# Kernel optimization log

Measured on AMD Instinct MI355X. Metric: run time of the kernel, lower is better.

Reference implementation:

```python
import jax, jax.numpy as jnp
from jax import lax
import numpy as np

D_MODEL = 1024
BATCH = 2
SEQ = 8192
DEPTH = 1
DEC_BATCH = 8
DEC_SEQ = 32
PAST_LEN = 4096

CHUNK = 64
Q_BLOCK = 128
H_A = 8
NOPE = 64
ROPE = 32
DV = 64
Q_RANK = 384
KV_RANK = 256
ROPE_BASE = 10000.0
H_B = 8
D_HB = 64
D_FF = 2816
CONV_W = 3
EPS = 1e-6
NEG = -1e30
MLA_SCALE = (NOPE + ROPE) ** -0.5
SB_SCALE = D_HB ** -0.5
IN_SPLITS = [int(v) for v in np.cumsum([Q_RANK, KV_RANK, ROPE, H_B * D_HB, H_B * D_HB, H_B * D_HB, D_MODEL])]
N_IN = Q_RANK + KV_RANK + ROPE + 3 * H_B * D_HB + 2 * D_MODEL


def rms_norm(x, g):
    xf = x.astype(jnp.float32)
    y = xf * lax.rsqrt(jnp.mean(xf * xf, axis=-1, keepdims=True) + EPS)
    return (y * g.astype(jnp.float32)).astype(x.dtype)


def rope_tables(pos, dtype):
    inv = ROPE_BASE ** (-jnp.arange(0, ROPE, 2, dtype=jnp.float32) / ROPE)
    ang = pos.astype(jnp.float32)[:, None] * inv[None, :]
    return jnp.cos(ang).astype(dtype), jnp.sin(ang).astype(dtype)


def apply_rope(x, cos, sin):
    x1, x2 = x[..., :ROPE // 2], x[..., ROPE // 2:]
    return jnp.concatenate([x1 * cos - x2 * sin, x2 * cos + x1 * sin], axis=-1)


def mixer_inputs(h, pos, w_in, g_q_lat, w_uq, g_kv_lat):
    B, T, _ = h.shape
    p = h @ w_in
    q_lat, c_kv, k_r, q_b, k_b, v_b, g_a, g_b = jnp.split(p, IN_SPLITS, axis=-1)
    q = (rms_norm(q_lat, g_q_lat) @ w_uq).reshape(B, T, H_A, NOPE + ROPE)
    cos, sin = rope_tables(pos, h.dtype)
    q_nope = q[..., :NOPE]
    q_rope = apply_rope(q[..., NOPE:], cos[:, None, :], sin[:, None, :])
    k_rope = apply_rope(k_r, cos, sin)
    c_kv = rms_norm(c_kv, g_kv_lat)
    shp = (B, T, H_B, D_HB)
    return (q_nope, q_rope, c_kv, k_rope, q_b.reshape(shp), k_b.reshape(shp), v_b.reshape(shp),
            jax.nn.sigmoid(g_a), jax.nn.sigmoid(g_b))


def expand_latent(c_kv, w_uk, w_uv):
    B, S, _ = c_kv.shape
    return (c_kv @ w_uk).reshape(B, S, H_A, NOPE), (c_kv @ w_uv).reshape(B, S, H_A, DV)


def mla_attend(q_nope, q_rope, qpos, k_nope, k_rope, v, kpos):
    s = (jnp.einsum('bqhd,bshd->bhqs', q_nope, k_nope)
         + jnp.einsum('bqhr,bsr->bhqs', q_rope, k_rope)).astype(jnp.float32) * MLA_SCALE
    mask = (kpos[None, :] // CHUNK) <= (qpos[:, None] // CHUNK)
    p = jax.nn.softmax(jnp.where(mask, s, NEG), axis=-1)
    return jnp.einsum('bhqs,bshd->bqhd', p.astype(v.dtype), v)


def sb_attend(q, qpos, k, v, kpos):
    z = jnp.einsum('bqhd,bshd->bhqs', q, k).astype(jnp.float32) * SB_SCALE
    mask = kpos[None, :] < qpos[:, None]
    sp = jnp.where(mask, jax.nn.softplus(z), 0.0)
    later = lax.cumsum(sp, axis=3, reverse=True) - sp
    a = jnp.where(mask, jnp.exp(jax.nn.log_sigmoid(z) - later), 0.0)
    return jnp.einsum('bhqs,bshd->bqhd', a.astype(v.dtype), v)


def sweep_query_blocks(attend, qs, qpos, kvs, kpos):
    B, T = qs[0].shape[:2]
    nb = T // Q_BLOCK
    qs_b = tuple(jnp.moveaxis(q.reshape((B, nb, Q_BLOCK) + q.shape[2:]), 1, 0) for q in qs)
    qpos_b = qpos.reshape(nb, Q_BLOCK)

    def body(args):
        return attend(*args[:-1], args[-1], *kvs, kpos)

    out = lax.map(body, qs_b + (qpos_b,))
    return jnp.moveaxis(out, 0, 1).reshape((B, T) + out.shape[3:])


def conv_ffn(h, conv_state, w_up, conv_w, conv_b, w_down):
    T = h.shape[1]
    u = h @ w_up
    u_ext = jnp.concatenate([conv_state, u], axis=1)
    y = conv_b
    for i in range(CONV_W):
        y = y + conv_w[i] * u_ext[:, i:i + T]
    a, b = jnp.split(y, 2, axis=-1)
    return (jax.nn.gelu(a, approximate=True) * b) @ w_down, u_ext[:, T:]


def encoder_layer(x, c, pos, past, w_ada, b_ada, g_pre_mix, g_post_mix, g_pre_ffn, g_post_ffn,
                  w_in, g_q_lat, w_uq, g_kv_lat, w_uk, w_uv, w_proj_a, w_proj_b, w_out,
                  w_up, conv_w, conv_b, w_down):
    B, T, _ = x.shape
    ada = jax.nn.silu(c) @ w_ada + b_ada
    sh1, sc1, gt1, sh2, sc2, gt2 = [a[:, None, :] for a in jnp.split(ada, 6, axis=-1)]
    h = rms_norm(x, g_pre_mix) * (1 + sc1) + sh1
    q_nope, q_rope, c_kv, k_rope, q_b, k_b, v_b, g_a, g_b = mixer_inputs(h, pos, w_in, g_q_lat, w_uq, g_kv_lat)
    if past is None:
        k_nope, v_a = expand_latent(c_kv, w_uk, w_uv)
        o_a = sweep_query_blocks(mla_attend, (q_nope, q_rope), pos, (k_nope, k_rope, v_a), pos)
        o_b = sweep_query_blocks(sb_attend, (q_b,), pos, (k_b, v_b), pos)
        conv_state = jnp.zeros((B, CONV_W - 1, 2 * D_FF), x.dtype)
    else:
        past_ckv, past_krope, past_k, past_v, conv_state = past
        kpos = jnp.arange(past_ckv.shape[1] + T, dtype=jnp.int32)
        k_nope, v_a = expand_latent(jnp.concatenate([past_ckv, c_kv], axis=1), w_uk, w_uv)
        o_a = mla_attend(q_nope, q_rope, pos, k_nope, jnp.concatenate([past_krope, k_rope], axis=1), v_a, kpos)
        o_b = sb_attend(q_b, pos, jnp.concatenate([past_k, k_b], axis=1),
                        jnp.concatenate([past_v, v_b], axis=1), kpos)
    merged = (g_a * (o_a.reshape(B, T, H_A * DV) @ w_proj_a)
              + g_b * (o_b.reshape(B, T, H_B * D_HB) @ w_proj_b))
    x = x + gt1 * rms_norm(merged @ w_out, g_post_mix)
    h2 = rms_norm(x, g_pre_ffn) * (1 + sc2) + sh2
    f, new_conv = conv_ffn(h2, conv_state, w_up, conv_w, conv_b, w_down)
    x = x + gt2 * rms_norm(f, g_post_ffn)
    return x, (c_kv, k_rope, k_b, v_b, new_conv)


def setup_inputs(seed: int = 0) -> dict:
    key = jax.random.key(seed)
    ks = iter(jax.random.split(key, 40))
    nrm = lambda shape, s=1.0: jax.random.normal(next(ks), shape, jnp.float32) * s
    gain = lambda n: 1.0 + nrm((DEPTH, n), 0.05)
    L = DEPTH
    return {
        "x_prompt": nrm((BATCH, SEQ, D_MODEL)),
        "x_sample": nrm((DEC_BATCH, DEC_SEQ, D_MODEL)),
        "cache_mla_ckv": nrm((L, DEC_BATCH, PAST_LEN, KV_RANK)),
        "cache_mla_krope": nrm((L, DEC_BATCH, PAST_LEN, ROPE)),
        "cache_sb_k": nrm((L, DEC_BATCH, PAST_LEN, H_B, D_HB)),
        "cache_sb_v": nrm((L, DEC_BATCH, PAST_LEN, H_B, D_HB)),
        "state_ffn_conv": nrm((L, DEC_BATCH, CONV_W - 1, 2 * D_FF)),
        "c_prompt": nrm((BATCH, D_MODEL)),
        "c_sample": nrm((DEC_BATCH, D_MODEL)),
        "w_ada": nrm((L, D_MODEL, 6 * D_MODEL), D_MODEL ** -0.5),
        "b_ada": nrm((L, 6 * D_MODEL), 0.01),
        "g_pre_mix": gain(D_MODEL),
        "g_post_mix": gain(D_MODEL),
        "g_pre_ffn": gain(D_MODEL),
        "g_post_ffn": gain(D_MODEL),
        "w_in": nrm((L, D_MODEL, N_IN), D_MODEL ** -0.5),
        "g_q_lat": gain(Q_RANK),
        "w_uq": nrm((L, Q_RANK, H_A * (NOPE + ROPE)), Q_RANK ** -0.5),
        "g_kv_lat": gain(KV_RANK),
        "w_uk": nrm((L, KV_RANK, H_A * NOPE), KV_RANK ** -0.5),
        "w_uv": nrm((L, KV_RANK, H_A * DV), KV_RANK ** -0.5),
        "w_proj_a": nrm((L, H_A * DV, D_MODEL), (H_A * DV) ** -0.5),
        "w_proj_b": nrm((L, H_B * D_HB, D_MODEL), (H_B * D_HB) ** -0.5),
        "w_out": nrm((L, D_MODEL, D_MODEL), D_MODEL ** -0.5),
        "w_up": nrm((L, D_MODEL, 2 * D_FF), D_MODEL ** -0.5),
        "conv_w": nrm((L, CONV_W, 2 * D_FF), CONV_W ** -0.5),
        "conv_b": nrm((L, 2 * D_FF), 0.01),
        "w_down": nrm((L, D_FF, D_MODEL), D_FF ** -0.5),
    }


def reference(x_prompt, x_sample, cache_mla_ckv, cache_mla_krope, cache_sb_k, cache_sb_v, state_ffn_conv,
              c_prompt, c_sample, w_ada, b_ada, g_pre_mix, g_post_mix, g_pre_ffn, g_post_ffn,
              w_in, g_q_lat, w_uq, g_kv_lat, w_uk, w_uv, w_proj_a, w_proj_b, w_out,
              w_up, conv_w, conv_b, w_down):
    past_len = cache_mla_ckv.shape[2]
    pos_p = jnp.arange(x_prompt.shape[1], dtype=jnp.int32)
    pos_s = past_len + jnp.arange(x_sample.shape[1], dtype=jnp.int32)
    xp, xs = x_prompt, x_sample
    st_p = [[] for _ in range(5)]
    st_s = [[] for _ in range(5)]
    for l in range(DEPTH):
        w = (w_ada[l], b_ada[l], g_pre_mix[l], g_post_mix[l], g_pre_ffn[l], g_post_ffn[l],
             w_in[l], g_q_lat[l], w_uq[l], g_kv_lat[l], w_uk[l], w_uv[l], w_proj_a[l], w_proj_b[l], w_out[l],
             w_up[l], conv_w[l], conv_b[l], w_down[l])
        xp, sp = encoder_layer(xp, c_prompt, pos_p, None, *w)
        past = (cache_mla_ckv[l], cache_mla_krope[l], cache_sb_k[l], cache_sb_v[l], state_ffn_conv[l])
        xs, ss = encoder_layer(xs, c_sample, pos_s, past, *w)
        for i in range(5):
            st_p[i].append(sp[i])
            st_s[i].append(ss[i])
    p_ckv, p_kr, p_k, p_v, p_conv = [jnp.stack(a, axis=0) for a in st_p]
    s_ckv, s_kr, s_k, s_v, s_conv = [jnp.stack(a, axis=0) for a in st_s]
    return (xp, xs, p_ckv, p_kr, p_k, p_v, p_conv, s_ckv, s_kr, s_k, s_v, s_conv)
```

## Files before the change

### kernel.hip

```cpp
#include <hip/hip_runtime.h>
#include <hip/hip_cooperative_groups.h>
#include <stdint.h>
#include <stdio.h>
#include <string.h>
namespace cg = cooperative_groups;

typedef unsigned short bf16_t;
typedef short bf16x8 __attribute__((ext_vector_type(8)));
typedef short s16x4 __attribute__((ext_vector_type(4)));
typedef float f32x2 __attribute__((ext_vector_type(2)));
typedef float f32x4 __attribute__((ext_vector_type(4)));
typedef float f32x16 __attribute__((ext_vector_type(16)));
typedef unsigned u32x2 __attribute__((ext_vector_type(2)));
typedef unsigned u32x4 __attribute__((ext_vector_type(4)));
typedef __bf16 bf2_t __attribute__((ext_vector_type(2)));
#define DI __device__ __forceinline__

constexpr int DM = 1024, TP = 8192, MP = 16384, MS = 256, MT = 16640, PAST = 4096, SKEYS = 4128, SKP = 4160;
constexpr int KVROWS = MP + 8 * SKEYS;
constexpr int KVROWS_PAD = KVROWS + 64;
constexpr int DFF = 2816, DFF2 = 5632;
constexpr float EPS = 1e-6f;
constexpr float LOG2E = 1.4426950408889634f, LN2 = 0.6931471805599453f;
constexpr int NTHREADS = 512;
constexpr int LDS_BYTES = 131072 + 8192;
constexpr long O_Y = 0, O_CKV_P = 17039360, O_KR_P = 21233664, O_SBK_P = 21757952, O_SBV_P = 30146560, O_CONV_P = 38535168,
               O_CKV_S = 38557696, O_KR_S = 38623232, O_SBK_S = 38631424, O_SBV_S = 38762496, O_CONV_S = 38893568;

struct TJob { const float* src; const float* kscale; bf16_t* dst; int lds, coff, ldd, Klen, Nlen, zero, tile0, pad; };
constexpr int NTJ = 22;

struct Params {
    const float *x_p, *x_s, *c_ckv, *c_kr, *c_sbk, *c_sbv, *c_conv, *c_p, *c_s;
    const float *w_ada, *b_ada, *g_pre_mix, *g_post_mix, *g_pre_ffn, *g_post_ffn, *g_kv, *conv_w, *conv_b;
    float* out;
    bf16_t *WupT, *WdownT, *WinT, *WgT, *WuqT, *WukvT, *WpaT, *WpbT, *WoutT;
    float* ropeT; float* ada; unsigned* ctr; unsigned* bar;
    bf16_t *h, *o, *qlat, *latent, *krope, *kb, *vbT_p, *vbT_s, *qb, *q, *kva, *vaT_p, *vaT_s, *gates, *merged, *m2, *h2, *u, *g, *f;
    TJob tj[NTJ]; int ntj_tiles; int phase_lo, phase_hi, pad0;
};

#define LAS __attribute__((address_space(3)))
typedef const Params __attribute__((address_space(4))) * KP;
DI KP kparams() { KP p = (KP)__builtin_amdgcn_kernarg_segment_ptr(); asm volatile("" : "+s"(p)); return p; }
DI int otid() { int t = threadIdx.x; asm volatile("" : "+v"(t)); return t; }
DI int obid() { int b = blockIdx.x; asm volatile("" : "+s"(b)); return b; }
DI int ogrid() { int g = gridDim.x; asm volatile("" : "+s"(g)); return g; }
DI unsigned pk2(float a, float b) { f32x2 f = {a, b}; bf2_t r = __builtin_convertvector(f, bf2_t); return __builtin_bit_cast(unsigned, r); }
DI float bf_lo(unsigned u) { return __uint_as_float(u << 16); }
DI float bf_hi(unsigned u) { return __uint_as_float(u & 0xffff0000u); }
DI int kvrow_of(int row) { if (row < MP) return row; const int r = row - MP; return MP + (r >> 5) * SKEYS + PAST + (r & 31); }
DI int pos_of(int row) { return row < MP ? (row & (TP - 1)) : PAST + ((row - MP) & 31); }
DI int ada_b(int row) { return row < MP ? (row >> 13) : 2 + ((row - MP) >> 5); }
DI float sigmoidf_(float x) { return 1.0f / (1.0f + __expf(-x)); }

constexpr int BM = 256, BK = 64, HALF = 128, HT = HALF * BK;
DI int lds_byte(int r, int c) { int st = (r >> 4) * 2 + (c >> 5), rr = r & 15, cc = c & 31, ob = rr * 64 + cc * 2; return st * 1024 + (ob ^ (((ob >> 9) & 1) << 5)); }
DI void stage_rc(int b, int& R, int& C) { int st = b / 1024, sb = b % 1024, swz = sb ^ (((sb >> 9) & 1) << 5); R = (st >> 1) * 16 + swz / 64; C = (st & 1) * 32 + (swz % 64) / 2; }

enum { E_INPROJ = 0, E_GATE, E_UQ, E_UKV, E_PROJA, E_PROJB, E_PLAIN, E_UP };
struct GemmDesc { const bf16_t* A; const bf16_t* Bt; bf16_t* C; int lda, ldb, ldc, K, nM, nN, epi, start; };

constexpr int HTB = HT * 2;
#define SA(b, h) (((b) * 2 + (h)) * HTB)
#define SB(b, h) ((4 + (b) * 2 + (h)) * HTB)
#define STAGE(bufoff, gbase, voff) do { _Pragma("unroll") for (int _i = 0; _i < 2; ++_i) \
    __builtin_amdgcn_global_load_lds((const unsigned*)((const char*)(gbase) + (voff)[_i]), (LAS unsigned*)(ldsl + (bufoff) + ldsw + _i * 8192), 16, 0, 0); } while (0)
#define LDA(dst, b, h) do { _Pragma("unroll") for (int m = 0; m < 4; ++m) _Pragma("unroll") for (int k = 0; k < 2; ++k) dst[m][k] = *(const LAS bf16x8*)(ldsl + SA(b, h) + aoff + m * 2048 + k * 1024); } while (0)
#define LDB(dst, b, h) do { _Pragma("unroll") for (int n = 0; n < 2; ++n) _Pragma("unroll") for (int k = 0; k < 2; ++k) dst[n][k] = *(const LAS bf16x8*)(ldsl + SB(b, h) + boff + n * 2048 + k * 1024); } while (0)
#define MMA(ai, bj, At, Bt_) do { __builtin_amdgcn_s_setprio(1); _Pragma("unroll") for (int m = 0; m < 4; ++m) _Pragma("unroll") for (int n = 0; n < 2; ++n) _Pragma("unroll") for (int k = 0; k < 2; ++k) \
      acc[ai][bj][m][n] = __builtin_amdgcn_mfma_f32_16x16x32_bf16(Bt_[n][k], At[m][k], acc[ai][bj][m][n], 0, 0, 0); \
    __builtin_amdgcn_s_setprio(0); } while (0)
#define WAIT_V(n) asm volatile("s_waitcnt vmcnt(" #n ")" ::: "memory")
#define WAIT_L(n) asm volatile("s_waitcnt lgkmcnt(" #n ")" ::: "memory")
#define BAR __builtin_amdgcn_s_barrier()
#define SCHED __builtin_amdgcn_sched_barrier(0)
#define ZERO_ACC do { _Pragma("unroll") for (int a_ = 0; a_ < 2; ++a_) _Pragma("unroll") for (int b_ = 0; b_ < 2; ++b_) _Pragma("unroll") for (int m_ = 0; m_ < 4; ++m_) _Pragma("unroll") for (int n_ = 0; n_ < 2; ++n_) \
    acc[a_][b_][m_][n_] = (f32x4){0.f, 0.f, 0.f, 0.f}; } while (0)

#define EPI_ROWS for (int ai = 0; ai < 2; ++ai) for (int m = 0; m < 4; ++m, ({ asm volatile("" ::: "memory"); }))
#define EPI_COLS for (int bj = 0; bj < 2; ++bj) for (int n = 0; n < 2; ++n)

DI void store_bf4(bf16_t* p, f32x4 v) { u32x2 w; w.x = pk2(v[0], v[1]); w.y = pk2(v[2], v[3]); *(u32x2*)p = w; }

DI void gemm_run(const GemmDesc& d, char* lds) {
    LAS char* ldsl = (LAS char*)lds;
    float* xl = (float*)(lds + 131072);
    float* xp = (float*)(lds + 131072 + 4096);
    const int G = ogrid(), nun = d.nM * d.nN, first = (int)((obid() + G - (d.start % G)) % G);
    if (first >= nun) return;
    const int tid = otid(), wid = __builtin_amdgcn_readfirstlane(tid >> 6), wr = wid >> 2, wc = wid & 3;
    const unsigned lda2 = (unsigned)d.lda * 2u, ldb2 = (unsigned)d.ldb * 2u;
    unsigned voffA[2], voffB[2];
    { const int lane = tid & 63;
#pragma unroll
      for (int i = 0; i < 2; ++i) { int R, C; stage_rc(tid * 16 + i * 8192, R, C); voffA[i] = (unsigned)R * lda2 + (unsigned)C * 2u; voffB[i] = (unsigned)R * ldb2 + (unsigned)C * 2u; }
      (void)lane; }
    const size_t kstep = 128, hA = (size_t)HALF * lda2, hB = (size_t)HALF * ldb2;
    const unsigned ldsw = (unsigned)wid * 1024u;
    const int aoff = lds_byte(wr * 64 + (tid & 15), ((tid & 63) >> 4) * 8), boff = lds_byte(wc * 32 + (tid & 15), ((tid & 63) >> 4) * 8);
    const int nt = d.K / BK;
    int u = first;
    const char* cA = (const char*)d.A + (size_t)(u / d.nN) * 2 * hA; const char* cB = (const char*)d.Bt + (size_t)(u % d.nN) * 2 * hB;
    f32x4 acc[2][2][4][2];
    ZERO_ACC;
    bf16x8 At[4][2], B0[2][2], B1[2][2];
    STAGE(SB(0, 0), cB, voffB); STAGE(SA(0, 0), cA, voffA); STAGE(SB(0, 1), cB + hB, voffB); STAGE(SA(0, 1), cA + hA, voffA);
    if (wr == 1) BAR;
    WAIT_V(4); BAR;
    STAGE(SB(1, 0), cB + kstep, voffB); STAGE(SA(1, 0), cA + kstep, voffA); STAGE(SB(1, 1), cB + hB + kstep, voffB);
    WAIT_V(6); BAR;
    for (;;) {
        const int un = u + G; const bool has_next = un < nun;
        const char* nA = has_next ? (const char*)d.A + (size_t)(un / d.nN) * 2 * hA : cA; const char* nB = has_next ? (const char*)d.Bt + (size_t)(un % d.nN) * 2 * hB : cB;
        for (int t = 0; t < nt; t += 2) {
            const bool last = (t == nt - 2);
            const char* a1 = cA + (size_t)(t + 1) * kstep;
            const char* a2 = last ? nA : cA + (size_t)(t + 2) * kstep; const char* b2 = last ? nB : cB + (size_t)(t + 2) * kstep;
            const char* a3 = a2 + kstep; const char* b3 = b2 + kstep;
            LDB(B0, 0, 0); SCHED; LDA(At, 0, 0); STAGE(SA(1, 1), a1 + hA, voffA);
            WAIT_L(8); BAR; WAIT_L(0); MMA(0, 0, At, B0); BAR; SCHED;
            LDB(B1, 0, 1); STAGE(SB(0, 0), b2, voffB);
            BAR; WAIT_L(0); MMA(0, 1, At, B1); BAR;
            LDA(At, 0, 1); STAGE(SA(0, 0), a2, voffA);
            BAR; WAIT_L(0); MMA(1, 0, At, B0); BAR; SCHED;
            STAGE(SB(0, 1), b2 + hB, voffB);
            WAIT_V(6); BAR; MMA(1, 1, At, B1); BAR;
            LDB(B0, 1, 0); SCHED; LDA(At, 1, 0); STAGE(SA(0, 1), a2 + hA, voffA);
            WAIT_L(8); BAR; WAIT_L(0); MMA(0, 0, At, B0); BAR; SCHED;
            LDB(B1, 1, 1); STAGE(SB(1, 0), b3, voffB);
            BAR; WAIT_L(0); MMA(0, 1, At, B1); BAR;
            LDA(At, 1, 1); STAGE(SA(1, 0), a3, voffA);
            BAR; WAIT_L(0); MMA(1, 0, At, B0); BAR; SCHED;
            STAGE(SB(1, 1), b3 + hB, voffB);
            WAIT_V(6); BAR; MMA(1, 1, At, B1); BAR;
        }
        if (wr == 0) BAR;
        {
        const int pm = u / d.nN, pn = u % d.nN, brow = pm * BM, bcol = pn * BM;
        if (d.epi == E_UQ) {
            const int tq_ = otid(), r = tq_ >> 1, hf = tq_ & 1;
            const u32x4* src = (const u32x4*)(d.A + (long)(brow + r) * 384 + hf * 192);
            float sq = 0.f;
#pragma unroll 4
            for (int i = 0; i < 24; ++i) { u32x4 v = src[i];
                for (int e = 0; e < 4; ++e) { float a_ = bf_lo(v[e]), b_ = bf_hi(v[e]); sq += a_ * a_ + b_ * b_; } }
            sq += __shfl_xor(sq, 1);
            if (hf == 0) xl[r] = rsqrtf(sq * (1.0f / 384.0f) + EPS);
            WAIT_L(0); BAR; asm volatile("" ::: "memory");
        }
        int lane_e = threadIdx.x & 63; asm volatile("" : "+v"(lane_e));
        const int fr = lane_e & 15, fq = lane_e >> 4;
        KP P = kparams();
        const int rbase = brow + wr * 64 + fr, cbase = bcol + wc * 32 + fq * 4;
        switch (d.epi) {
        case E_INPROJ: {
            if (pn == 0) {
#pragma unroll
                EPI_ROWS { const int row = rbase + ai * 128 + m * 16;
#pragma unroll
                    EPI_COLS store_bf4(P->qlat + (long)row * 384 + (cbase + bj * 128 + n * 16), acc[ai][bj][m][n]); }
            } else if (pn == 1) {
#pragma unroll
                EPI_ROWS { const int row = rbase + ai * 128 + m * 16;
#pragma unroll
                    for (int n = 0; n < 2; ++n) store_bf4(P->qlat + (long)row * 384 + 256 + (wc * 32 + fq * 4 + n * 16), acc[ai][0][m][n]);
                    if (wc == 0) {
                        const int pos = pos_of(row);
                        const f32x4 cs0 = *(const f32x4*)(P->ropeT + (long)pos * 32 + fq * 8), cs1 = *(const f32x4*)(P->ropeT + (long)pos * 32 + fq * 8 + 4);
                        const f32x4 x1 = acc[ai][1][m][0], x2 = acc[ai][1][m][1];
                        f32x4 co = {cs0[0], cs0[2], cs1[0], cs1[2]}, si = {cs0[1], cs0[3], cs1[1], cs1[3]};
                        f32x4 o1 = x1 * co - x2 * si, o2 = x2 * co + x1 * si;
                        float* of = P->out + (row < MP ? O_KR_P + (long)row * 32 : O_KR_S + (long)(row - MP) * 32);
                        *(f32x4*)(of + fq * 4) = o1; *(f32x4*)(of + 16 + fq * 4) = o2;
                        bf16_t* ob = P->krope + (long)kvrow_of(row) * 32;
                        store_bf4(ob + fq * 4, o1); store_bf4(ob + 16 + fq * 4, o2);
                    } }
            } else if (pn == 2) {
                float ss[2][4];
#pragma unroll
                EPI_ROWS { float s = 0.f;
#pragma unroll
                    EPI_COLS { const f32x4 v = acc[ai][bj][m][n]; s += v[0] * v[0] + v[1] * v[1] + v[2] * v[2] + v[3] * v[3]; }
                    s += __shfl_xor(s, 16); s += __shfl_xor(s, 32); ss[ai][m] = s;
                    if (fq == 0) xp[(ai * 128 + wr * 64 + m * 16 + fr) * 4 + wc] = s; }
                WAIT_L(0); BAR; asm volatile("" ::: "memory");
#pragma unroll
                EPI_ROWS { const int rl = ai * 128 + wr * 64 + m * 16 + fr, row = brow + rl;
                    const f32x4 pp = *(const f32x4*)(xp + rl * 4);
                    const float rstd = rsqrtf((pp[0] + pp[1] + pp[2] + pp[3]) * (1.0f / 256.0f) + EPS);
                    float* of = P->out + (row < MP ? O_CKV_P + (long)row * 256 : O_CKV_S + (long)(row - MP) * 256);
                    bf16_t* ob = P->latent + (long)kvrow_of(row) * 256;
#pragma unroll
                    EPI_COLS { const int c = wc * 32 + fq * 4 + bj * 128 + n * 16;
                        const f32x4 gv = *(const f32x4*)(P->g_kv + c); const f32x4 o = acc[ai][bj][m][n] * rstd * gv;
                        *(f32x4*)(of + c) = o; store_bf4(ob + c, o); } }
            } else if (pn <= 4) {
#pragma unroll
                EPI_ROWS { const int row = rbase + ai * 128 + m * 16;
#pragma unroll
                    EPI_COLS store_bf4(P->qb + (long)row * 512 + (cbase - 768 + bj * 128 + n * 16), acc[ai][bj][m][n] * 0.125f); }
            } else if (pn <= 6) {
#pragma unroll
                EPI_ROWS { const int row = rbase + ai * 128 + m * 16;
                    float* of = P->out + (row < MP ? O_SBK_P + (long)row * 512 : O_SBK_S + (long)(row - MP) * 512);
                    bf16_t* ob = P->kb + (long)kvrow_of(row) * 512;
#pragma unroll
                    EPI_COLS { const int c = cbase - 1280 + bj * 128 + n * 16; *(f32x4*)(of + c) = acc[ai][bj][m][n]; store_bf4(ob + c, acc[ai][bj][m][n]); } }
            } else {
#pragma unroll
                EPI_ROWS { const int row = rbase + ai * 128 + m * 16;
                    float* of = P->out + (row < MP ? O_SBV_P + (long)row * 512 : O_SBV_S + (long)(row - MP) * 512);
                    bf16_t* vt; int ldv;
                    if (row < MP) { vt = P->vbT_p + (long)(row >> 13) * 512 * TP + (row & (TP - 1)); ldv = TP; }
                    else { const int r = row - MP; vt = P->vbT_s + (long)(r >> 5) * 512 * SKP + PAST + (r & 31); ldv = SKP; }
#pragma unroll
                    EPI_COLS { const int c = cbase - 1792 + bj * 128 + n * 16; const f32x4 v = acc[ai][bj][m][n]; *(f32x4*)(of + c) = v;
                        const unsigned w0 = pk2(v[0], v[1]), w1 = pk2(v[2], v[3]);
                        vt[(long)(c + 0) * ldv] = (bf16_t)(w0 & 0xffff); vt[(long)(c + 1) * ldv] = (bf16_t)(w0 >> 16);
                        vt[(long)(c + 2) * ldv] = (bf16_t)(w1 & 0xffff); vt[(long)(c + 3) * ldv] = (bf16_t)(w1 >> 16); } }
            }
        } break;
        case E_GATE: {
#pragma unroll
            EPI_ROWS { const int row = rbase + ai * 128 + m * 16;
#pragma unroll
                EPI_COLS { const f32x4 v = acc[ai][bj][m][n]; f32x4 s = {sigmoidf_(v[0]), sigmoidf_(v[1]), sigmoidf_(v[2]), sigmoidf_(v[3])};
                    store_bf4(P->gates + (long)row * 2048 + (cbase + bj * 128 + n * 16), s); } }
        } break;
        case E_UQ: {
            const float qs = 0.10206207261596577f * LOG2E;
#pragma unroll
            EPI_ROWS { const int rl = ai * 128 + wr * 64 + m * 16 + fr, row = brow + rl; const float rs = xl[rl] * qs;
#pragma unroll
                for (int bj = 0; bj < 2; ++bj) { const int grp = pn * 8 + bj * 4 + wc; bf16_t* dst = P->q + (long)row * 768 + grp * 32 + fq * 4;
                    f32x4 v0 = acc[ai][bj][m][0] * rs, v1 = acc[ai][bj][m][1] * rs;
                    if (grp % 3 == 2) {
                        const int pos = pos_of(row);
                        const f32x4 cs0 = *(const f32x4*)(P->ropeT + (long)pos * 32 + fq * 8), cs1 = *(const f32x4*)(P->ropeT + (long)pos * 32 + fq * 8 + 4);
                        f32x4 co = {cs0[0], cs0[2], cs1[0], cs1[2]}, si = {cs0[1], cs0[3], cs1[1], cs1[3]};
                        const f32x4 o1 = v0 * co - v1 * si, o2 = v1 * co + v0 * si; v0 = o1; v1 = o2;
                    }
                    store_bf4(dst, v0); store_bf4(dst + 16, v1); } }
        } break;
        case E_UKV: {
#pragma unroll
            EPI_ROWS { const int row = rbase + ai * 128 + m * 16;
                if (pn < 2) {
#pragma unroll
                    EPI_COLS store_bf4(P->kva + (long)row * 512 + (cbase + bj * 128 + n * 16), acc[ai][bj][m][n]);
                } else {
                    bf16_t* vt; int ldv;
                    if (row < MP) { vt = P->vaT_p + (long)(row >> 13) * 512 * TP + (row & (TP - 1)); ldv = TP; }
                    else { const int r = row - MP, b = r / SKEYS; vt = P->vaT_s + (long)b * 512 * SKP + (r - b * SKEYS); ldv = SKP; }
                    if (row < KVROWS) {
#pragma unroll
                        EPI_COLS { const int c = cbase - 512 + bj * 128 + n * 16; const f32x4 v = acc[ai][bj][m][n];
                            const unsigned w0 = pk2(v[0], v[1]), w1 = pk2(v[2], v[3]);
                            vt[(long)(c + 0) * ldv] = (bf16_t)(w0 & 0xffff); vt[(long)(c + 1) * ldv] = (bf16_t)(w0 >> 16);
                            vt[(long)(c + 2) * ldv] = (bf16_t)(w1 & 0xffff); vt[(long)(c + 3) * ldv] = (bf16_t)(w1 >> 16); }
                    }
                } }
        } break;
        case E_PROJA: case E_PROJB: {
            const int goff = d.epi == E_PROJA ? 0 : 1024;
#pragma unroll
            EPI_ROWS { const int row = rbase + ai * 128 + m * 16;
#pragma unroll
                EPI_COLS { const int c = cbase + bj * 128 + n * 16; const u32x2 gw = *(const u32x2*)(P->gates + (long)row * 2048 + goff + c);
                    f32x4 gv = {bf_lo(gw.x), bf_hi(gw.x), bf_lo(gw.y), bf_hi(gw.y)}; f32x4 v = acc[ai][bj][m][n] * gv;
                    bf16_t* dst = P->merged + (long)row * 1024 + c;
                    if (d.epi == E_PROJB) { const u32x2 pw = *(const u32x2*)dst; f32x4 pv = {bf_lo(pw.x), bf_hi(pw.x), bf_lo(pw.y), bf_hi(pw.y)}; v += pv; }
                    store_bf4(dst, v); } }
        } break;
        case E_PLAIN: {
#pragma unroll
            EPI_ROWS { const int row = rbase + ai * 128 + m * 16;
#pragma unroll
                EPI_COLS store_bf4(d.C + (long)row * d.ldc + (cbase + bj * 128 + n * 16), acc[ai][bj][m][n]); }
        } break;
        case E_UP: {
#pragma unroll
            EPI_ROWS { const int row = rbase + ai * 128 + m * 16;
                float* cf = nullptr;
                if (row < MP) { const int t = row & (TP - 1); if (t >= TP - 2) cf = P->out + O_CONV_P + (long)((row >> 13) * 2 + (t - (TP - 2))) * DFF2; }
                else { const int r = row - MP, t = r & 31; if (t >= 30) cf = P->out + O_CONV_S + (long)((r >> 5) * 2 + (t - 30)) * DFF2; }
#pragma unroll
                EPI_COLS { const int c = cbase + bj * 128 + n * 16; store_bf4(P->u + (long)row * DFF2 + c, acc[ai][bj][m][n]);
                    if (cf) *(f32x4*)(cf + c) = acc[ai][bj][m][n]; } }
        } break;
        }
        }
        if (!has_next) break;
        ZERO_ACC;
        u = un; cA = nA; cB = nB;
        if (wr == 1) BAR;
    }
    WAIT_V(0);
    BAR;
}

#define MFMA32(a, b, c) __builtin_amdgcn_mfma_f32_32x32x16_bf16((a), (b), (c), 0, 0, 0)
template <int KIND, int KSTEPS  >
DI void gemm_small(KP P, const bf16_t* A, int lda, const bf16_t* Bt, int ldb, int N, bf16_t* C, int ldc, char* lds) {
    const int tid = otid(), lane = tid & 63, w = tid >> 6, r = lane & 31, hh = lane >> 5, G = ogrid();
    const int ntask = 8 * (N >> 5);
    float* part = (float*)lds;
    for (int task = obid(); task < ntask; task += G) {
        const int rb = task & 7, cb = task >> 3, row0 = MP + rb * 32, col0 = cb * 32;
#pragma unroll
        for (int pass = 0; pass < (KIND == 2 ? 2 : 1); ++pass) {
            const bf16_t* ap = A + pass * 512 + (long)(row0 + r) * lda + w * (KSTEPS * 16) + 8 * hh;
            const bf16_t* bp = (pass ? P->WpbT : Bt) + (long)(col0 + r) * ldb + w * (KSTEPS * 16) + 8 * hh;
            f32x16 acc;
#pragma unroll
            for (int i = 0; i < 16; ++i) acc[i] = 0.f;
            constexpr int UN = KSTEPS > 11 ? 11 : KSTEPS;
#pragma unroll 1
            for (int s0 = 0; s0 < KSTEPS; s0 += UN) {
                bf16x8 af[UN], bf[UN];
#pragma unroll
                for (int s = 0; s < UN; ++s) { af[s] = *(const bf16x8*)(ap + (s0 + s) * 16); bf[s] = *(const bf16x8*)(bp + (s0 + s) * 16); }
#pragma unroll
                for (int s = 0; s < UN; ++s) acc = MFMA32(bf[s], af[s], acc);
            }
            float* pp = part + ((pass * 8 + w) * 32 + r) * 32 + 4 * hh;
#pragma unroll
            for (int g = 0; g < 4; ++g) *(f32x4*)(pp + 8 * g) = (f32x4){acc[4 * g], acc[4 * g + 1], acc[4 * g + 2], acc[4 * g + 3]};
        }
        __syncthreads();
        {
            const int e = tid * 2, rr = e >> 5, cc = e & 31;
            f32x2 s1 = {0.f, 0.f}, s2 = {0.f, 0.f};
#pragma unroll
            for (int ww = 0; ww < 8; ++ww) { s1 += *(const f32x2*)(part + (ww * 32 + rr) * 32 + cc); if (KIND == 2) s2 += *(const f32x2*)(part + ((8 + ww) * 32 + rr) * 32 + cc); }
            const long row = row0 + rr; const int col = col0 + cc;
            if (KIND == 1) { s1[0] = sigmoidf_(s1[0]); s1[1] = sigmoidf_(s1[1]); }
            if (KIND == 2) { const unsigned ga = *(const unsigned*)(P->gates + row * 2048 + col), gb = *(const unsigned*)(P->gates + row * 2048 + 1024 + col);
                s1[0] = s1[0] * bf_lo(ga) + s2[0] * bf_lo(gb); s1[1] = s1[1] * bf_hi(ga) + s2[1] * bf_hi(gb); }
            *(unsigned*)(C + row * ldc + col) = pk2(s1[0], s1[1]);
        }
        __syncthreads();
    }
}

DI int crow(int i, int h) { return (i & 3) + 8 * (i >> 2) + 4 * h; }

template <int MODE>
DI void attn_unit(KP P, char* lds, bool sample, int b, int h, int ublk) {
    constexpr int DQK = MODE == 0 ? 96 : 64, KS = DQK * 2 + 16, VS = 144, NS = DQK / 16;
    constexpr int KBYTES = 64 * KS, BUF = KBYTES + 64 * VS;
    const int tid = otid(), w = tid >> 6, lane = tid & 63, ql = lane & 31, hh = lane >> 5;
    const int kvrow0 = sample ? MP + b * SKEYS : b * TP;
    const int qrow0 = sample ? MP + b * 32 : b * TP + ublk * 256;
    const int ntiles = sample ? 65 : 4 * (ublk + 1);
    const int t0 = sample ? 0 : ublk * 256 + w * 32, tq = t0 + ql;
    int klim, wmax, wmin;
    if (MODE == 0) { if (sample) { klim = wmax = wmin = SKEYS; } else { klim = ((tq >> 6) + 1) << 6; wmax = (((t0 + 31) >> 6) + 1) << 6; wmin = ((t0 >> 6) + 1) << 6; } }
    else { if (sample) { klim = PAST + tq; wmax = PAST + 31; wmin = PAST; } else { klim = tq; wmax = t0 + 31; wmin = t0; } }
    const bool wactive = sample ? (w == 0) : true;
    const bf16_t* Kp; const bf16_t* Qp; const bf16_t* VT; int ldq; long ldv;
    if (MODE == 0) { Kp = P->kva + (long)kvrow0 * 512 + h * 64; Qp = P->q + (long)qrow0 * 768 + h * 96; ldq = 768;
        VT = sample ? P->vaT_s + (long)(b * 512 + h * 64) * SKP : P->vaT_p + (long)(b * 512 + h * 64) * TP; }
    else { Kp = P->kb + (long)kvrow0 * 512 + h * 64; Qp = P->qb + (long)qrow0 * 512 + h * 64; ldq = 512;
        VT = sample ? P->vbT_s + (long)(b * 512 + h * 64) * SKP : P->vbT_p + (long)(b * 512 + h * 64) * TP; }
    ldv = sample ? SKP : TP;
    const bf16_t* Kr = P->krope + (long)kvrow0 * 32;

    bf16x8 qf[NS];
    if (wactive) {
        const bf16_t* qp = Qp + (long)(w * 32 + ql) * ldq + 8 * hh;
#pragma unroll
        for (int s = 0; s < NS; ++s) qf[s] = *(const bf16x8*)(qp + 16 * s);
    } else {
#pragma unroll
        for (int s = 0; s < NS; ++s) qf[s] = (bf16x8){0, 0, 0, 0, 0, 0, 0, 0};
    }
    f32x16 O0, O1;
#pragma unroll
    for (int i = 0; i < 16; ++i) { O0[i] = 0.f; O1[i] = 0.f; }
    float mrun = -INFINITY, lrun = 0.f, carry = 0.f;
    bool wdone = !wactive;
    volatile int* flags = (volatile int*)(lds + 65536 + 64);

    u32x4 rk0, rk1, rv;
    const int krow_s = tid >> 3, kc_s = tid & 7, rrow_s = tid >> 2, rc_s = tid & 3;
    const bool f32path = (MODE == 1) && sample;
    const float* Kf = P->c_sbk + ((long)b * PAST * 512 + h * 64); const float* Vf = P->c_sbv + ((long)b * PAST * 512 + h * 64);
    auto load_tile = [&](int kt) {
        if (f32path && kt < 64) {
            const float* kp_ = Kf + (long)(kt * 64 + krow_s) * 512 + kc_s * 8; const float* vp_ = Vf + (long)(kt * 64 + krow_s) * 512 + kc_s * 8;
            const f32x4 a0 = *(const f32x4*)kp_, a1 = *(const f32x4*)(kp_ + 4), c0 = *(const f32x4*)vp_, c1 = *(const f32x4*)(vp_ + 4);
            rk0.x = pk2(a0[0], a0[1]); rk0.y = pk2(a0[2], a0[3]); rk0.z = pk2(a1[0], a1[1]); rk0.w = pk2(a1[2], a1[3]);
            rv.x = pk2(c0[0], c0[1]); rv.y = pk2(c0[2], c0[3]); rv.z = pk2(c1[0], c1[1]); rv.w = pk2(c1[2], c1[3]);
            return;
        }
        rk0 = *(const u32x4*)(Kp + (long)(kt * 64 + krow_s) * 512 + kc_s * 8);
        if (MODE == 0 && tid < 256) rk1 = *(const u32x4*)(Kr + (long)(kt * 64 + rrow_s) * 32 + rc_s * 8);
        rv = *(const u32x4*)(VT + (long)krow_s * ldv + kt * 64 + kc_s * 8);
    };
    auto store_tile = [&](int buf, int kt) {
        char* kb_ = lds + buf * BUF; char* vb_ = kb_ + KBYTES;
        *(u32x4*)(kb_ + krow_s * KS + kc_s * 16) = rk0;
        if (f32path && kt < 64) {
#pragma unroll
            for (int e = 0; e < 4; ++e) { *(bf16_t*)(vb_ + (kc_s * 8 + 2 * e) * VS + krow_s * 2) = (bf16_t)(rv[e] & 0xffff); *(bf16_t*)(vb_ + (kc_s * 8 + 2 * e + 1) * VS + krow_s * 2) = (bf16_t)(rv[e] >> 16); }
            return;
        }
        if (MODE == 0 && tid < 256) *(u32x4*)(kb_ + rrow_s * KS + 128 + rc_s * 16) = rk1;
        *(u32x4*)(vb_ + krow_s * VS + kc_s * 16) = rv;
    };
    load_tile(ntiles - 1); store_tile(0, ntiles - 1);
    __syncthreads();
    for (int it = 0; it < ntiles; ++it) {
        const int kt = ntiles - 1 - it, cur = it & 1;
        if (it + 1 < ntiles) load_tile(kt - 1);
        if (wactive && !wdone && kt * 64 < wmax) {
            const char* kb_ = lds + cur * BUF; const char* vb_ = kb_ + KBYTES;
            f32x16 S0, S1;
#pragma unroll
            for (int i = 0; i < 16; ++i) { S0[i] = 0.f; S1[i] = 0.f; }
#pragma unroll
            for (int s = 0; s < NS; ++s) {
                const bf16x8 k0 = *(const bf16x8*)(kb_ + ql * KS + (16 * s + 8 * hh) * 2);
                const bf16x8 k1 = *(const bf16x8*)(kb_ + (32 + ql) * KS + (16 * s + 8 * hh) * 2);
                S0 = MFMA32(k0, qf[s], S0); S1 = MFMA32(k1, qf[s], S1);
            }
            const bool need_mask = (kt * 64 + 64 > wmin);
            const int kbase = kt * 64 + 4 * hh;
            if (MODE == 0) {
                if (need_mask) {
#pragma unroll
                    for (int i = 0; i < 16; ++i) { const int key = kbase + (i & 3) + 8 * (i >> 2);
                        if (key >= klim) S0[i] = -INFINITY; if (key + 32 >= klim) S1[i] = -INFINITY; }
                }
                float mx = S0[0];
#pragma unroll
                for (int i = 1; i < 16; ++i) mx = fmaxf(mx, S0[i]);
#pragma unroll
                for (int i = 0; i < 16; ++i) mx = fmaxf(mx, S1[i]);
                mx = fmaxf(mx, __shfl_xor(mx, 32));
                const float mnew = fmaxf(mrun, mx);
                const float alpha = __builtin_amdgcn_exp2f(mrun - mnew);
                mrun = mnew;
                float ps = 0.f;
#pragma unroll
                for (int i = 0; i < 16; ++i) { S0[i] = __builtin_amdgcn_exp2f(S0[i] - mnew); S1[i] = __builtin_amdgcn_exp2f(S1[i] - mnew); ps += S0[i] + S1[i]; }
                lrun = lrun * alpha + ps;
#pragma unroll
                for (int i = 0; i < 16; ++i) { O0[i] *= alpha; O1[i] *= alpha; }
            } else {
                float gs[2][4], gp[2][4];
                f32x16 SP0, SP1;
#pragma unroll
                for (int i = 0; i < 16; ++i) { const int key = kbase + (i & 3) + 8 * (i >> 2);
                    { const float z = S0[i]; const float t = __builtin_amdgcn_exp2f(-fabsf(z) * LOG2E); float sp = fmaxf(z, 0.f) + LN2 * __builtin_amdgcn_logf(1.0f + t);
                      if (need_mask && key >= klim) sp = 0.f; SP0[i] = sp; }
                    { const float z = S1[i]; const float t = __builtin_amdgcn_exp2f(-fabsf(z) * LOG2E); float sp = fmaxf(z, 0.f) + LN2 * __builtin_amdgcn_logf(1.0f + t);
                      if (need_mask && key + 32 >= klim) sp = 0.f; SP1[i] = sp; } }
#pragma unroll
                for (int g = 0; g < 4; ++g) { gs[0][g] = (SP0[4 * g] + SP0[4 * g + 1]) + (SP0[4 * g + 2] + SP0[4 * g + 3]);
                    gs[1][g] = (SP1[4 * g] + SP1[4 * g + 1]) + (SP1[4 * g + 2] + SP1[4 * g + 3]); }
#pragma unroll
                for (int g = 0; g < 4; ++g) { gp[0][g] = __shfl_xor(gs[0][g], 32); gp[1][g] = __shfl_xor(gs[1][g], 32); }
                float running = carry;
#pragma unroll
                for (int blk = 1; blk >= 0; --blk)
#pragma unroll
                    for (int g = 3; g >= 0; --g) {
                        const float sum1 = hh ? gs[blk][g] : gp[blk][g], sum0 = hh ? gp[blk][g] : gs[blk][g];
                        const float mybase = hh ? running : running + sum1;
                        running += sum0 + sum1;
                        float later = mybase;
#pragma unroll
                        for (int j = 3; j >= 0; --j) { const int i = 4 * g + j; const int key = kbase + j + 8 * g + 32 * blk;
                            const float z = blk ? S1[i] : S0[i], sp = blk ? SP1[i] : SP0[i];
                            float a = __builtin_amdgcn_exp2f((z - sp - later) * LOG2E);
                            if (need_mask && key >= klim) a = 0.f;
                            later += sp;
                            if (blk) S1[i] = a; else S0[i] = a; }
                    }
                carry = running;
                wdone = __all((carry > 104.0f) || (klim <= 0));
            }
            bf16x8 pf[2][2];
#pragma unroll
            for (int s = 0; s < 2; ++s) {
                u32x4 a, c;
                a.x = pk2(S0[8 * s], S0[8 * s + 1]); a.y = pk2(S0[8 * s + 2], S0[8 * s + 3]); a.z = pk2(S0[8 * s + 4], S0[8 * s + 5]); a.w = pk2(S0[8 * s + 6], S0[8 * s + 7]);
                c.x = pk2(S1[8 * s], S1[8 * s + 1]); c.y = pk2(S1[8 * s + 2], S1[8 * s + 3]); c.z = pk2(S1[8 * s + 4], S1[8 * s + 5]); c.w = pk2(S1[8 * s + 6], S1[8 * s + 7]);
                pf[0][s] = __builtin_bit_cast(bf16x8, a); pf[1][s] = __builtin_bit_cast(bf16x8, c);
            }
#pragma unroll
            for (int blk = 0; blk < 2; ++blk)
#pragma unroll
                for (int s = 0; s < 2; ++s) {
                    const int koff = (32 * blk + 16 * s + 4 * hh) * 2;
                    const s16x4 lo0 = *(const s16x4*)(vb_ + ql * VS + koff), hi0 = *(const s16x4*)(vb_ + ql * VS + koff + 16);
                    const s16x4 lo1 = *(const s16x4*)(vb_ + (32 + ql) * VS + koff), hi1 = *(const s16x4*)(vb_ + (32 + ql) * VS + koff + 16);
                    const bf16x8 v0 = __builtin_shufflevector(lo0, hi0, 0, 1, 2, 3, 4, 5, 6, 7), v1 = __builtin_shufflevector(lo1, hi1, 0, 1, 2, 3, 4, 5, 6, 7);
                    O0 = MFMA32(v0, pf[blk][s], O0); O1 = MFMA32(v1, pf[blk][s], O1);
                }
        }
        if (it + 1 < ntiles) store_tile(cur ^ 1, kt - 1);
        if (MODE == 1 && lane == 0) flags[(it & 1) * 8 + w] = wdone ? 1 : 0;
        __syncthreads();
        if (MODE == 1) { int alld = 1;
#pragma unroll
            for (int ww = 0; ww < 8; ++ww) alld &= flags[(it & 1) * 8 + ww];
            if (alld) break; }
    }
    if (wactive) {
        float inv = 1.0f;
        if (MODE == 0) { const float lt = lrun + __shfl_xor(lrun, 32); inv = 1.0f / lt; }
        bf16_t* op = P->o + (long)(qrow0 + w * 32 + ql) * 1024 + (MODE == 0 ? 0 : 512) + h * 64 + 4 * hh;
#pragma unroll
        for (int g = 0; g < 4; ++g) {
            f32x4 a = {O0[4 * g] * inv, O0[4 * g + 1] * inv, O0[4 * g + 2] * inv, O0[4 * g + 3] * inv};
            f32x4 c = {O1[4 * g] * inv, O1[4 * g + 1] * inv, O1[4 * g + 2] * inv, O1[4 * g + 3] * inv};
            store_bf4(op + 8 * g, a); store_bf4(op + 32 + 8 * g, c);
        }
    }
}

DI void attn_phase(KP P, char* lds, int cidx) {
    unsigned* slot = (unsigned*)(lds + 65536);
    for (;;) {
        if (threadIdx.x == 0) *slot = atomicAdd(P->ctr + cidx, 1u);
        __syncthreads();
        const unsigned idx = *slot;
        __syncthreads();
        if (idx >= 1152u) break;
        bool sample; int mode, b, h, ublk = 0;
        if (idx < 128u) { sample = true; mode = idx >> 6; b = (idx >> 3) & 7; h = idx & 7; }
        else { const int j = idx - 128; sample = false; ublk = 31 - (j >> 5); const int r = j & 31; mode = r >> 4; b = (r >> 3) & 1; h = r & 7; }
        if (mode == 0) attn_unit<0>(P, lds, sample, b, h, ublk); else attn_unit<1>(P, lds, sample, b, h, ublk);
    }
}

DI void phase0(KP P, char* lds) {
    const int tid = otid(), G = ogrid(), bid = obid(), w = tid >> 6, lane = tid & 63;
    for (int item = bid; item < 96; item += G) {
        float* sc = (float*)lds; float* red = (float*)(lds + 40960);
        for (int i = tid; i < 10240; i += NTHREADS) { const int bb = i >> 10, k = i & 1023; const float cv = bb < 2 ? P->c_p[bb * 1024 + k] : P->c_s[(bb - 2) * 1024 + k]; sc[i] = cv / (1.0f + __expf(-cv)); }
        __syncthreads();
        const int col = item * 64 + lane;
        float a0 = 0, a1 = 0, a2 = 0, a3 = 0, a4 = 0, a5 = 0, a6 = 0, a7 = 0, a8 = 0, a9 = 0;
        for (int k0 = w * 128; k0 < w * 128 + 128; k0 += 16) {
            float wv[16];
#pragma unroll
            for (int j = 0; j < 16; ++j) wv[j] = P->w_ada[(long)(k0 + j) * 6144 + col];
#pragma unroll
            for (int j = 0; j < 16; ++j) { const int k = k0 + j;
                a0 += sc[k] * wv[j]; a1 += sc[1024 + k] * wv[j]; a2 += sc[2048 + k] * wv[j]; a3 += sc[3072 + k] * wv[j]; a4 += sc[4096 + k] * wv[j];
                a5 += sc[5120 + k] * wv[j]; a6 += sc[6144 + k] * wv[j]; a7 += sc[7168 + k] * wv[j]; a8 += sc[8192 + k] * wv[j]; a9 += sc[9216 + k] * wv[j]; }
        }
        float* rr = red + w * 640 + lane;
        rr[0] = a0; rr[64] = a1; rr[128] = a2; rr[192] = a3; rr[256] = a4; rr[320] = a5; rr[384] = a6; rr[448] = a7; rr[512] = a8; rr[576] = a9;
        __syncthreads();
        for (int i = tid; i < 640; i += NTHREADS) { float s = 0.f; for (int ww = 0; ww < 8; ++ww) s += red[ww * 640 + i];
            const int bb = i >> 6, l = i & 63; P->ada[bb * 6144 + item * 64 + l] = s + P->b_ada[item * 64 + l]; }
        __syncthreads();
    }
    {
// ... 401 lines not shown
```

Measured before the change: 1.370 ms.

## Merge MMA phases in GEMM main loop and vectorize transposed V stores via DPP

```diff
diff --git a/kernel.hip b/kernel.hip
--- a/kernel.hip
+++ b/kernel.hip
@@ -81,6 +81,15 @@
 #define EPI_ROWS for (int ai = 0; ai < 2; ++ai) for (int m = 0; m < 4; ++m, ({ asm volatile("" ::: "memory"); }))
 #define EPI_COLS for (int bj = 0; bj < 2; ++bj) for (int n = 0; n < 2; ++n)
 
+DI float dpp_xor1(float x) { return __int_as_float(__builtin_amdgcn_mov_dpp(__float_as_int(x), 0xB1, 0xF, 0xF, true)); }
+DI float dpp_xor2(float x) { return __int_as_float(__builtin_amdgcn_mov_dpp(__float_as_int(x), 0x4E, 0xF, 0xF, true)); }
+DI f32x4 quad_transpose(f32x4 v, int i) {
+    { const float a = (i & 1) ? v[0] : v[1], c = (i & 1) ? v[2] : v[3]; const float ra = dpp_xor1(a), rc = dpp_xor1(c);
+      if (i & 1) { v[0] = ra; v[2] = rc; } else { v[1] = ra; v[3] = rc; } }
+    { const float a = (i & 2) ? v[0] : v[2], c = (i & 2) ? v[1] : v[3]; const float ra = dpp_xor2(a), rc = dpp_xor2(c);
+      if (i & 2) { v[0] = ra; v[1] = rc; } else { v[2] = ra; v[3] = rc; } }
+    return v;
+}
 DI void store_bf4(bf16_t* p, f32x4 v) { u32x2 w; w.x = pk2(v[0], v[1]); w.y = pk2(v[2], v[3]); *(u32x2*)p = w; }
 
 DI void gemm_run(const GemmDesc& d, char* lds) {
@@ -105,9 +114,9 @@
     f32x4 acc[2][2][4][2];
     ZERO_ACC;
     bf16x8 At[4][2], B0[2][2], B1[2][2];
-    STAGE(SB(0, 0), cB, voffB); STAGE(SA(0, 0), cA, voffA); STAGE(SB(0, 1), cB + hB, voffB); STAGE(SA(0, 1), cA + hA, voffA);
+    STAGE(SB(0, 0), cB, voffB); STAGE(SB(0, 1), cB + hB, voffB); STAGE(SA(0, 0), cA, voffA); STAGE(SA(0, 1), cA + hA, voffA);
     if (wr == 1) BAR;
-    WAIT_V(4); BAR;
+    WAIT_V(2); BAR;
     STAGE(SB(1, 0), cB + kstep, voffB); STAGE(SA(1, 0), cA + kstep, voffA); STAGE(SB(1, 1), cB + hB + kstep, voffB);
     WAIT_V(6); BAR;
     for (;;) {
@@ -118,22 +127,14 @@
             const char* a1 = cA + (size_t)(t + 1) * kstep;
             const char* a2 = last ? nA : cA + (size_t)(t + 2) * kstep; const char* b2 = last ? nB : cB + (size_t)(t + 2) * kstep;
             const char* a3 = a2 + kstep; const char* b3 = b2 + kstep;
-            LDB(B0, 0, 0); SCHED; LDA(At, 0, 0); STAGE(SA(1, 1), a1 + hA, voffA);
-            WAIT_L(8); BAR; WAIT_L(0); MMA(0, 0, At, B0); BAR; SCHED;
-            LDB(B1, 0, 1); STAGE(SB(0, 0), b2, voffB);
-            BAR; WAIT_L(0); MMA(0, 1, At, B1); BAR;
-            LDA(At, 0, 1); STAGE(SA(0, 0), a2, voffA);
-            BAR; WAIT_L(0); MMA(1, 0, At, B0); BAR; SCHED;
-            STAGE(SB(0, 1), b2 + hB, voffB);
-            WAIT_V(6); BAR; MMA(1, 1, At, B1); BAR;
-            LDB(B0, 1, 0); SCHED; LDA(At, 1, 0); STAGE(SA(0, 1), a2 + hA, voffA);
-            WAIT_L(8); BAR; WAIT_L(0); MMA(0, 0, At, B0); BAR; SCHED;
-            LDB(B1, 1, 1); STAGE(SB(1, 0), b3, voffB);
-            BAR; WAIT_L(0); MMA(0, 1, At, B1); BAR;
-            LDA(At, 1, 1); STAGE(SA(1, 0), a3, voffA);
-            BAR; WAIT_L(0); MMA(1, 0, At, B0); BAR; SCHED;
-            STAGE(SB(1, 1), b3 + hB, voffB);
-            WAIT_V(6); BAR; MMA(1, 1, At, B1); BAR;
+            LDB(B0, 0, 0); LDB(B1, 0, 1); SCHED; LDA(At, 0, 0); STAGE(SA(1, 1), a1 + hA, voffA);
+            WAIT_V(8); WAIT_L(0); BAR; MMA(0, 0, At, B0); MMA(0, 1, At, B1); BAR; SCHED;
+            LDA(At, 0, 1); STAGE(SB(0, 0), b2, voffB); STAGE(SB(0, 1), b2 + hB, voffB); STAGE(SA(0, 0), a2, voffA);
+            WAIT_V(8); WAIT_L(0); BAR; MMA(1, 0, At, B0); MMA(1, 1, At, B1); BAR; SCHED;
+            LDB(B0, 1, 0); LDB(B1, 1, 1); SCHED; LDA(At, 1, 0); STAGE(SA(0, 1), a2 + hA, voffA);
+            WAIT_V(8); WAIT_L(0); BAR; MMA(0, 0, At, B0); MMA(0, 1, At, B1); BAR; SCHED;
+            LDA(At, 1, 1); STAGE(SB(1, 0), b3, voffB); STAGE(SB(1, 1), b3 + hB, voffB); STAGE(SA(1, 0), a3, voffA);
+            WAIT_V(8); WAIT_L(0); BAR; MMA(1, 0, At, B0); MMA(1, 1, At, B1); BAR; SCHED;
         }
         if (wr == 0) BAR;
         {
@@ -211,14 +212,13 @@
 #pragma unroll
                 EPI_ROWS { const int row = rbase + ai * 128 + m * 16;
                     float* of = P->out + (row < MP ? O_SBV_P + (long)row * 512 : O_SBV_S + (long)(row - MP) * 512);
+                    const int qi = fr & 3, row4 = row - qi;
                     bf16_t* vt; int ldv;
-                    if (row < MP) { vt = P->vbT_p + (long)(row >> 13) * 512 * TP + (row & (TP - 1)); ldv = TP; }
-                    else { const int r = row - MP; vt = P->vbT_s + (long)(r >> 5) * 512 * SKP + PAST + (r & 31); ldv = SKP; }
+                    if (row4 < MP) { vt = P->vbT_p + (long)(row4 >> 13) * 512 * TP + (row4 & (TP - 1)); ldv = TP; }
+                    else { const int r = row4 - MP; vt = P->vbT_s + (long)(r >> 5) * 512 * SKP + PAST + (r & 31); ldv = SKP; }
 #pragma unroll
                     EPI_COLS { const int c = cbase - 1792 + bj * 128 + n * 16; const f32x4 v = acc[ai][bj][m][n]; *(f32x4*)(of + c) = v;
-                        const unsigned w0 = pk2(v[0], v[1]), w1 = pk2(v[2], v[3]);
-                        vt[(long)(c + 0) * ldv] = (bf16_t)(w0 & 0xffff); vt[(long)(c + 1) * ldv] = (bf16_t)(w0 >> 16);
-                        vt[(long)(c + 2) * ldv] = (bf16_t)(w1 & 0xffff); vt[(long)(c + 3) * ldv] = (bf16_t)(w1 >> 16); } }
+                        store_bf4(vt + (long)(c + qi) * ldv, quad_transpose(v, qi)); } }
             }
         } break;
         case E_GATE: {
@@ -250,16 +250,13 @@
 #pragma unroll
                     EPI_COLS store_bf4(P->kva + (long)row * 512 + (cbase + bj * 128 + n * 16), acc[ai][bj][m][n]);
                 } else {
+                    const int qi = fr & 3, row4 = row - qi;
                     bf16_t* vt; int ldv;
-                    if (row < MP) { vt = P->vaT_p + (long)(row >> 13) * 512 * TP + (row & (TP - 1)); ldv = TP; }
-                    else { const int r = row - MP, b = r / SKEYS; vt = P->vaT_s + (long)b * 512 * SKP + (r - b * SKEYS); ldv = SKP; }
-                    if (row < KVROWS) {
-#pragma unroll
-                        EPI_COLS { const int c = cbase - 512 + bj * 128 + n * 16; const f32x4 v = acc[ai][bj][m][n];
-                            const unsigned w0 = pk2(v[0], v[1]), w1 = pk2(v[2], v[3]);
-                            vt[(long)(c + 0) * ldv] = (bf16_t)(w0 & 0xffff); vt[(long)(c + 1) * ldv] = (bf16_t)(w0 >> 16);
-                            vt[(long)(c + 2) * ldv] = (bf16_t)(w1 & 0xffff); vt[(long)(c + 3) * ldv] = (bf16_t)(w1 >> 16); }
-                    }
+                    if (row4 < MP) { vt = P->vaT_p + (long)(row4 >> 13) * 512 * TP + (row4 & (TP - 1)); ldv = TP; }
+                    else { const int r = row4 - MP, b = r / SKEYS; vt = P->vaT_s + (long)b * 512 * SKP + (r - b * SKEYS); ldv = SKP; }
+#pragma unroll
+                    EPI_COLS { const int c = cbase - 512 + bj * 128 + n * 16; const f32x4 vtr = quad_transpose(acc[ai][bj][m][n], qi);
+                        if (row4 < KVROWS) store_bf4(vt + (long)(c + qi) * ldv, vtr); }
                 } }
         } break;
         case E_PROJA: case E_PROJB: {
```

After: 1.366 ms. No clear change (-0.3%).
